# Performance work log

Measured on AMD Instinct MI355X. Metric: run time of the kernel, lower is better.

The kernel has to match this reference:

```python
"""Hybrid diffusion / flow-matching backbone: 4 post-norm (DeepNorm) layers over latent tokens with an un-noised context prefix.

Each layer = [adaLN-modulated parallel token-mixer sub-layer] + [adaLN-modulated squared-ReLU MLP sub-layer].
The token-mixer sub-layer runs three branches on the same normalised, modulated input, all fed by ONE combined input projection:
  A: FNet-style Fourier mixing (real part of a 2-D DFT over (positions, group channels)) on 4 channel groups,
  B: multi-head latent attention (low-rank compressed KV, decoupled 2-D rotary key),
  C: grouped-query attention with per-head RMS-normalised q/k and 2-D axial rotary positions,
each projected to D_MODEL, merged with per-channel sigmoid gates (one per branch), then ONE output projection.
Context tokens share all weights, are modulated by c_ctx, and read only context tokens; latent queries attend in one
softmax to all latent keys plus all context keys.

Inputs: x (BATCH, SEQ, D_MODEL), c (BATCH, D_MODEL), ctx (BATCH, CTX_LEN, D_MODEL), c_ctx (D_MODEL,), per-layer weights
stacked on a leading DEPTH axis. Output: latent stream (BATCH, SEQ, D_MODEL).
"""
import jax, jax.numpy as jnp
from jax import lax

D_MODEL = 1024
BATCH = 8
SEQ = 2048
DEPTH = 4

CTX_LEN = 256
GRID_W = 64
Q_BLOCK = 128
ROPE_THETA = 10000.0
EPS = 1e-6

F_GROUPS = 4
F_GROUP_DIM = 128
F_WIDTH = F_GROUPS * F_GROUP_DIM
MLA_HEADS = 8
MLA_Q_RANK = 256
MLA_KV_RANK = 256
MLA_NOPE_DIM = 64
MLA_ROPE_DIM = 32
MLA_QK_DIM = MLA_NOPE_DIM + MLA_ROPE_DIM
MLA_V_DIM = 64
MLA_WIDTH = MLA_HEADS * MLA_V_DIM
GQA_HEADS = 8
GQA_KV_HEADS = 2
GQA_GROUP = GQA_HEADS // GQA_KV_HEADS
GQA_HEAD_DIM = 64
GQA_WIDTH = GQA_HEADS * GQA_HEAD_DIM
GQA_KV_WIDTH = GQA_KV_HEADS * GQA_HEAD_DIM

N_BRANCHES = 3
D_FF = 4 * D_MODEL
N_MOD = 6

KV_COLS = MLA_KV_RANK + MLA_ROPE_DIM + 2 * GQA_KV_WIDTH
KV_SPLITS = (MLA_KV_RANK, MLA_KV_RANK + MLA_ROPE_DIM, MLA_KV_RANK + MLA_ROPE_DIM + GQA_KV_WIDTH)
REST_SPLITS = (F_WIDTH, F_WIDTH + MLA_Q_RANK, F_WIDTH + MLA_Q_RANK + GQA_WIDTH)
IN_COLS = KV_COLS + F_WIDTH + MLA_Q_RANK + GQA_WIDTH + N_BRANCHES * D_MODEL


def layer_norm(x, g=None, b=None):
    xf = x.astype(jnp.float32)
    mu = xf.mean(-1, keepdims=True)
    var = jnp.square(xf - mu).mean(-1, keepdims=True)
    y = (xf - mu) * lax.rsqrt(var + EPS)
    if g is not None:
        y = y * g.astype(jnp.float32) + b.astype(jnp.float32)
    return y.astype(x.dtype)


def rms_norm(x, g):
    xf = x.astype(jnp.float32)
    y = xf * lax.rsqrt(jnp.square(xf).mean(-1, keepdims=True) + EPS)
    return (y * g.astype(jnp.float32)).astype(x.dtype)


def modulate(x, shift, scale):
    return layer_norm(x) * (1 + scale) + shift


def rope_angles(rows, cols, d_rot):
    n = d_rot // 4
    freqs = ROPE_THETA ** (-jnp.arange(n, dtype=jnp.float32) / n)
    ang = jnp.concatenate([rows[:, None] * freqs, cols[:, None] * freqs], axis=-1)
    return jnp.cos(ang), jnp.sin(ang)


def apply_rope(x, cos, sin):
    x1, x2 = jnp.split(x, 2, axis=-1)
    cos = cos[:, None, :].astype(x.dtype)
    sin = sin[:, None, :].astype(x.dtype)
    return jnp.concatenate([x1 * cos - x2 * sin, x1 * sin + x2 * cos], axis=-1)


def attend(q, k, v):
    """Bidirectional softmax attention swept in Q_BLOCK-query blocks.
    q: (B, S, Hkv, G, dk) pre-scaled; k: (B, T, Hkv, dk); v: (B, T, Hkv, dv) -> (B, S, Hkv*G*dv)."""
    B, S, Hk, G, dk = q.shape
    nb = S // Q_BLOCK
    qb = jnp.moveaxis(q.reshape(B, nb, Q_BLOCK, Hk, G, dk), 1, 0)

    def block(qi):
        s = jnp.einsum("bqkgd,btkd->bkgqt", qi, k).astype(jnp.float32)
        w = jax.nn.softmax(s, axis=-1).astype(v.dtype)
        return jnp.einsum("bkgqt,btkd->bqkgd", w, v)

    o = lax.map(block, qb)
    return jnp.moveaxis(o, 0, 1).reshape(B, S, Hk * G * v.shape[-1])


def fourier_mix(u):
    B, S, _ = u.shape
    ug = u.reshape(B, S, F_GROUPS, F_GROUP_DIM).astype(jnp.float32)
    f = jnp.fft.fft2(ug, axes=(1, 3), norm="ortho").real
    return f.reshape(B, S, F_WIDTH).astype(u.dtype)


def kv_parts(p, lw, rope):
    """Keys/values of the two attention branches from the key/value columns of the combined projection."""
    B, T, _ = p.shape
    c_kv, k_r, k_g, v_g = jnp.split(p[..., :KV_COLS], KV_SPLITS, axis=-1)
    c_kv = rms_norm(c_kv, lw["mla_kv_g"])
    k_nope = (c_kv @ lw["w_uk"]).reshape(B, T, MLA_HEADS, MLA_NOPE_DIM)
    v_m = (c_kv @ lw["w_uv"]).reshape(B, T, MLA_HEADS, MLA_V_DIM)
    k_r = k_r[:, :, None, :]
    k_g = rms_norm(k_g.reshape(B, T, GQA_KV_HEADS, GQA_HEAD_DIM), lw["gqa_k_g"])
    v_g = v_g.reshape(B, T, GQA_KV_HEADS, GQA_HEAD_DIM)
    if rope is not None:
        k_r = apply_rope(k_r, *rope[0])
        k_g = apply_rope(k_g, *rope[1])
    k_m = jnp.concatenate([k_nope, jnp.broadcast_to(k_r, (B, T, MLA_HEADS, MLA_ROPE_DIM))], axis=-1)
    return (k_m, v_m, k_g, v_g)


def mixer(p, kv, lw, rope):
    """Parallel gated token-mixer branches; p: combined projection (B, S, IN_COLS)."""
    B, S, _ = p.shape
    k_m, v_m, k_g, v_g = kv
    f_in, c_q, q_g, gate_logits = jnp.split(p[..., KV_COLS:], REST_SPLITS, axis=-1)
    y_f = fourier_mix(f_in) @ lw["w_fo"]
    q_m = (rms_norm(c_q, lw["mla_q_g"]) @ lw["w_uq"]).reshape(B, S, MLA_HEADS, MLA_QK_DIM)
    q_nope, q_rope = jnp.split(q_m, [MLA_NOPE_DIM], axis=-1)
    q_g = rms_norm(q_g.reshape(B, S, GQA_HEADS, GQA_HEAD_DIM), lw["gqa_q_g"])
    if rope is not None:
        q_rope = apply_rope(q_rope, *rope[0])
        q_g = apply_rope(q_g, *rope[1])
    q_m = jnp.concatenate([q_nope, q_rope], axis=-1)[:, :, :, None, :] * (MLA_QK_DIM ** -0.5)
    y_m = attend(q_m, k_m, v_m) @ lw["w_mo"]
    q_g = q_g.reshape(B, S, GQA_KV_HEADS, GQA_GROUP, GQA_HEAD_DIM) * (GQA_HEAD_DIM ** -0.5)
    y_g = attend(q_g, k_g, v_g) @ lw["w_go"]
    g_f, g_m, g_g = jnp.split(jax.nn.sigmoid(gate_logits + lw["b_gate"]), N_BRANCHES, axis=-1)
    return (g_f * y_f + g_m * y_m + g_g * y_g) @ lw["w_o"]


def sq_relu_mlp(h, lw):
    return jnp.square(jax.nn.relu(h @ lw["w1"])) @ lw["w2"]


def setup_inputs(seed: int = 0) -> dict:
    key = jax.random.key(seed)
    ks = iter(jax.random.split(key, 32))

    def nrm(shape, scale):
        return jax.random.normal(next(ks), shape, jnp.float32) * scale

    def gain(shape):
        return 1.0 + nrm(shape, 0.02)

    L, D = DEPTH, D_MODEL
    beta = (8.0 * DEPTH) ** -0.25
    return {
        "x": nrm((BATCH, SEQ, D), 1.0),
        "c": nrm((BATCH, D), 1.0),
        "ctx": nrm((BATCH, CTX_LEN, D), 1.0),
        "c_ctx": nrm((D,), 1.0),
        "w_ada": nrm((L, D, N_MOD * D), 0.5 * D ** -0.5),
        "b_ada": nrm((L, N_MOD * D), 0.01),
        "w_in": nrm((L, D, IN_COLS), D ** -0.5),
        "b_gate": nrm((L, N_BRANCHES * D), 0.01),
        "mla_q_g": gain((L, MLA_Q_RANK)),
        "mla_kv_g": gain((L, MLA_KV_RANK)),
        "w_uq": nrm((L, MLA_Q_RANK, MLA_HEADS * MLA_QK_DIM), MLA_Q_RANK ** -0.5),
        "w_uk": nrm((L, MLA_KV_RANK, MLA_HEADS * MLA_NOPE_DIM), MLA_KV_RANK ** -0.5),
        "w_uv": nrm((L, MLA_KV_RANK, MLA_HEADS * MLA_V_DIM), MLA_KV_RANK ** -0.5),
        "gqa_q_g": gain((L, GQA_HEAD_DIM)),
        "gqa_k_g": gain((L, GQA_HEAD_DIM)),
        "w_fo": nrm((L, F_WIDTH, D), F_WIDTH ** -0.5),
        "w_mo": nrm((L, MLA_WIDTH, D), MLA_WIDTH ** -0.5),
        "w_go": nrm((L, GQA_WIDTH, D), GQA_WIDTH ** -0.5),
        "w_o": nrm((L, D, D), beta * D ** -0.5),
        "ln1_g": gain((L, D)),
        "ln1_b": nrm((L, D), 0.02),
        "w1": nrm((L, D, D_FF), D ** -0.5),
        "w2": nrm((L, D_FF, D), beta * D_FF ** -0.5),
        "ln2_g": gain((L, D)),
        "ln2_b": nrm((L, D), 0.02),
    }


def reference(x, c, ctx, c_ctx, w_ada, b_ada, w_in, b_gate, mla_q_g, mla_kv_g, w_uq, w_uk, w_uv,
              gqa_q_g, gqa_k_g, w_fo, w_mo, w_go, w_o, ln1_g, ln1_b, w1, w2, ln2_g, ln2_b):
    B, S, D = x.shape
    ROWS = S // GRID_W
    rows = jnp.repeat(jnp.arange(ROWS), GRID_W).astype(jnp.float32)
    cols = jnp.tile(jnp.arange(GRID_W), ROWS).astype(jnp.float32)
    rope = (rope_angles(rows, cols, MLA_ROPE_DIM), rope_angles(rows, cols, GQA_HEAD_DIM))
    alpha = (2.0 * DEPTH) ** 0.25
    xc = ctx
    for l in range(DEPTH):
        last = l == DEPTH - 1
        lw = {
            "w_in": w_in[l], "b_gate": b_gate[l], "mla_q_g": mla_q_g[l], "mla_kv_g": mla_kv_g[l],
            "w_uq": w_uq[l], "w_uk": w_uk[l], "w_uv": w_uv[l], "gqa_q_g": gqa_q_g[l],
            "gqa_k_g": gqa_k_g[l], "w_fo": w_fo[l], "w_mo": w_mo[l], "w_go": w_go[l], "w_o": w_o[l],
            "w1": w1[l], "w2": w2[l],
        }
        mod_x = (jax.nn.silu(c) @ w_ada[l] + b_ada[l])[:, None, :]
        mod_c = (jax.nn.silu(c_ctx) @ w_ada[l] + b_ada[l])[None, None, :]
        sh1, sc1, g1, sh2, sc2, g2 = jnp.split(mod_x, N_MOD, axis=-1)
        csh1, csc1, cg1, csh2, csc2, cg2 = jnp.split(mod_c, N_MOD, axis=-1)

        h_x = modulate(x, sh1, sc1)
        h_c = modulate(xc, csh1, csc1)
        p_x = h_x @ lw["w_in"]
        p_c = h_c @ (lw["w_in"][:, :KV_COLS] if last else lw["w_in"])
        kv_c = kv_parts(p_c, lw, None)
        kv_x = kv_parts(p_x, lw, rope)
        kv_all = (
            jnp.concatenate([kv_c[0], kv_x[0]], axis=1),
            jnp.concatenate([kv_c[1], kv_x[1]], axis=1),
            jnp.concatenate([kv_c[2], kv_x[2]], axis=1),
            jnp.concatenate([kv_c[3], kv_x[3]], axis=1),
        )
        mix_x = mixer(p_x, kv_all, lw, rope)
        x = layer_norm(alpha * x + g1 * mix_x, ln1_g[l], ln1_b[l])
        x = layer_norm(alpha * x + g2 * sq_relu_mlp(modulate(x, sh2, sc2), lw), ln2_g[l], ln2_b[l])

        if not last:
            mix_c = mixer(p_c, kv_c, lw, None)
            xc = layer_norm(alpha * xc + cg1 * mix_c, ln1_g[l], ln1_b[l])
            xc = layer_norm(alpha * xc + cg2 * sq_relu_mlp(modulate(xc, csh2, csc2), lw), ln2_g[l], ln2_b[l])
    return x
```

## Files before the change

### kernel.hip

```cpp
#include <hip/hip_runtime.h>
#include <hip/hip_cooperative_groups.h>
#include <cstdio>
#include <cstdint>
namespace cg = cooperative_groups;

#define LAS __attribute__((address_space(3)))
#define DI __device__ __forceinline__
typedef unsigned short bf16_t;
typedef short bf16x8 __attribute__((ext_vector_type(8)));
typedef short s16x4 __attribute__((ext_vector_type(4)));
typedef float f32x2 __attribute__((ext_vector_type(2)));
typedef float f32x4 __attribute__((ext_vector_type(4)));
typedef float f32x16 __attribute__((ext_vector_type(16)));
typedef unsigned u32x4 __attribute__((ext_vector_type(4)));
typedef unsigned u32x2 __attribute__((ext_vector_type(2)));
typedef __bf16 bf16x2_t __attribute__((ext_vector_type(2)));

#ifndef MK_ONE_LAUNCH
#define MK_ONE_LAUNCH 1
#endif
#ifndef OPQ_MASK
#if MK_ONE_LAUNCH
#define OPQ_MASK 7
#else
// ... 313 lines not shown
        const bool is_v = (!is_q) && (wc >= 2);
        const float* gain = is_q ? inl(F, I_GQG, 64) : inl(F, I_GKG, 64);
        f32x4 gv[2][2];
#pragma unroll
        for (int bj = 0; bj < 2; ++bj) { gv[bj][0] = *(const f32x4*)(gain + 32 * bj + 8 * fq); gv[bj][1] = *(const f32x4*)(gain + 32 * bj + 8 * fq + 4); }
        bf16_t* dst; int ld, colb;
        if (is_q) { dst = (bf16_t*)(ws + WS_QG); ld = 512; colb = ((u.pn - 3) * 4 + wc) * 64; }
        else if (!is_v) { dst = (bf16_t*)(ws + WS_KG); ld = 128; colb = wc * 64; }
        else { dst = (bf16_t*)(ws + WS_VG); ld = 128; colb = (wc - 2) * 64; }
        const bool rope = (row0 < ML);
        const float* rg = (const float*)(ws + WS_ROPEG);
        const float qs = is_q ? QS_GQA : 1.f;
        FOR_AI_M { const int r = row0 + EPI_ROWS(ai, m);
            f32x4 x[2][2];
#pragma unroll
            for (int bj = 0; bj < 2; ++bj) { x[bj][0] = acc[ai][bj][m][0]; x[bj][1] = acc[ai][bj][m][1]; }
            if (!is_v) {
                float s = 0.f;
#pragma unroll
                for (int bj = 0; bj < 2; ++bj)
#pragma unroll
                    for (int n = 0; n < 2; ++n) s += (x[bj][n][0] * x[bj][n][0] + x[bj][n][1] * x[bj][n][1]) + (x[bj][n][2] * x[bj][n][2] + x[bj][n][3] * x[bj][n][3]);
                s += shx(s, 16, fr + 16 * fq); s += shx(s, 32, fr + 16 * fq);
                const float rstd = 1.f / sqrtf(s * (1.f / 64.f) + EPS);
#pragma unroll
                for (int bj = 0; bj < 2; ++bj)
#pragma unroll
                    for (int n = 0; n < 2; ++n) x[bj][n] = x[bj][n] * rstd * gv[bj][n];
                if (rope) {
                    const float* rr = rg + (size_t)(r & 2047) * 64 + 8 * fq;
#pragma unroll
                    for (int n = 0; n < 2; ++n) { const f32x4 cs = *(const f32x4*)(rr + 4 * n), sn = *(const f32x4*)(rr + 32 + 4 * n);
                        const f32x4 x1 = x[0][n], x2 = x[1][n]; x[0][n] = x1 * cs - x2 * sn; x[1][n] = x1 * sn + x2 * cs; }
                }
#pragma unroll
                for (int bj = 0; bj < 2; ++bj)
#pragma unroll
                    for (int n = 0; n < 2; ++n) x[bj][n] = x[bj][n] * qs;
            }
#pragma unroll
            for (int bj = 0; bj < 2; ++bj) *(u32x4*)(dst + (size_t)r * ld + colb + 32 * bj + 8 * fq) = pk8(x[bj][0], x[bj][1]);
            if (m & 1) ROW_FENCE;
        }
    }
};

struct EpiG2 {
    const Frame& F;
    DI void operator()(Acc& acc, const Unit& u, int wr, int wc, int fr, int fq) const {
        unsigned char* ws = F.ws; const int row0 = u.pm * 256;
        const float* ss = (const float*)(ws + (u.job == 0 ? WS_SSKV : WS_SSQ));
        bf16_t* dst; int ld; float sc = 1.f;
        if (u.job == 0) { dst = (bf16_t*)(ws + (u.pn < 2 ? WS_KN : WS_VM)) + (u.pn & 1) * 256; ld = 512; }
        else { dst = (bf16_t*)(ws + WS_QM); ld = 768; sc = QS_MLA; }
        const bool ropet = (u.job == 1 && u.pn == 2);
        const bool rope = ropet && row0 < ML;
        const float* rm = (const float*)(ws + WS_ROPEM) + 4 * fq;
        int colv[2];
#pragma unroll
        for (int bj = 0; bj < 2; ++bj) {
            if (u.job == 0) colv[bj] = EPI_COL8(bj);
            else if (!ropet) { const int c = u.pn * 256 + EPI_COL8(bj); colv[bj] = (c >> 6) * 96 + (c & 63); }
            else { const int c = EPI_COL8(bj); colv[bj] = (c >> 5) * 96 + 64 + (c & 31); }
        }
        FOR_AI_M { const int r = row0 + EPI_ROWS(ai, m);
            const f32x4 s4 = *(const f32x4*)(ss + (size_t)r * 4);
            const float rstd = sc * __builtin_amdgcn_rsqf(((s4[0] + s4[1]) + (s4[2] + s4[3])) * (1.f / 256.f) + EPS);
            f32x4 cs = {1.f, 1.f, 1.f, 1.f}, sn = {0.f, 0.f, 0.f, 0.f};
            if (rope) { const float* rr = rm + (size_t)(r & 2047) * 32; cs = *(const f32x4*)rr; sn = *(const f32x4*)(rr + 16); }
#pragma unroll
            for (int bj = 0; bj < 2; ++bj) {
                const f32x4 x1 = acc[ai][bj][m][0] * rstd, x2 = acc[ai][bj][m][1] * rstd;
                f32x4 a = x1, b = x2;
                if (ropet) { a = x1 * cs - x2 * sn; b = x1 * sn + x2 * cs; }
                *(u32x4*)(dst + (size_t)r * ld + colv[bj]) = pk8(a, b);
            }
            ROW_FENCE;
        }
    }
};

struct EpiDft {
    bf16_t* dst; int zrows, ld;
    DI void operator()(Acc& acc, const Unit& u, int wr, int wc, int fr, int fq) const {
        FOR_AI_M { const int r = u.z * zrows + u.pm * 256 + EPI_ROWS(ai, m);
#pragma unroll
            for (int bj = 0; bj < 2; ++bj) *(u32x4*)(dst + (size_t)r * ld + u.pn * 256 + EPI_COL8(bj)) = pk8(acc[ai][bj][m][0], acc[ai][bj][m][1]); }
    }
};

struct EpiG3 {
    const Frame& F;
    DI void operator()(Acc& acc, const Unit& u, int wr, int wc, int fr, int fq) const {
        const bf16_t* gate = (const bf16_t*)(F.ws + WS_GATE); bf16_t* Y = (bf16_t*)(F.ws + WS_HB);
        const int row0 = u.pm * 256, col0 = u.pn * 256;
        const int s1 = u.seg < 2 ? u.seg + 1 : u.seg;
#pragma unroll
        for (int aim = 0; aim < 4; ++aim) { const int ai = aim >> 1, mb = (aim & 1) * 2;
            u32x4 ga[4][2], gb[4][2];
#pragma unroll
            for (int m = mb; m < mb + 2; ++m)
#pragma unroll
                for (int bj = 0; bj < 2; ++bj) { const size_t o = (size_t)(row0 + EPI_ROWS(ai, m)) * 3072 + col0 + EPI_COL8(bj);
                    ga[m][bj] = *(const u32x4*)(gate + o + u.seg * 1024); if (u.seg < 2) gb[m][bj] = *(const u32x4*)(gate + o + s1 * 1024); }
#pragma unroll
            for (int m = mb; m < mb + 2; ++m) { const int r = row0 + EPI_ROWS(ai, m);
#pragma unroll
                for (int bj = 0; bj < 2; ++bj) {
                    float g0[8]; unpk8(ga[m][bj], g0);
                    if (u.seg < 2) { float g1[8]; unpk8(gb[m][bj], g1);
#pragma unroll
                        for (int e = 0; e < 8; ++e) g0[e] = g0[e] * __builtin_amdgcn_rcpf(fmaxf(g1[e], 1e-20f)); }
#pragma unroll
                    for (int e = 0; e < 4; ++e) { acc[ai][bj][m][0][e] *= g0[e]; acc[ai][bj][m][1][e] *= g0[4 + e]; }
                    if (u.seg == 2) *(u32x4*)(Y + (size_t)r * 1024 + col0 + EPI_COL8(bj)) = pk8(acc[ai][bj][m][0], acc[ai][bj][m][1]);
                }
            }
            ROW_FENCE;
        }
    }
};

struct EpiRes {
    const Frame& F; int which; bool from_input;
    int lnmode;
    DI void operator()(Acc& acc, const Unit& u, int wr, int wc, int fr, int fq) const {
        const int row0 = u.pm * 256, col0 = u.pn * 256;
        const float* g = modp(F, F.l, modrow_of_tile(row0), which) + col0;
        const bool ln = (lnmode != 0) && row0 < ML;
        const float* st = (const float*)(F.ws + (lnmode == 1 ? WS_ST1 : WS_ST2));
        const float* lg = lnmode == 1 ? pin(F, I_LN1G) + F.l * 1024 : pin(F, I_LN2G) + (F.l > 0 ? F.l - 1 : 0) * 1024;
        const float* lb = lnmode == 1 ? pin(F, I_LN1B) + F.l * 1024 : pin(F, I_LN2B) + (F.l > 0 ? F.l - 1 : 0) * 1024;
        {
#pragma unroll
            for (int bj = 0; bj < 2; ++bj) {
                f32x4 gv0 = *(const f32x4*)(g + EPI_COL8(bj)), gv1 = *(const f32x4*)(g + EPI_COL8(bj) + 4);
                f32x4 c0 = {0.f, 0.f, 0.f, 0.f}, c1 = {0.f, 0.f, 0.f, 0.f};
                if (ln) { c0 = *(const f32x4*)(lb + col0 + EPI_COL8(bj)) * ALPHA; c1 = *(const f32x4*)(lb + col0 + EPI_COL8(bj) + 4) * ALPHA; }
#pragma unroll
                for (int ai = 0; ai < 2; ++ai)
#pragma unroll
                    for (int m = 0; m < 4; ++m) { acc[ai][bj][m][0] = acc[ai][bj][m][0] * gv0 + c0; acc[ai][bj][m][1] = acc[ai][bj][m][1] * gv1 + c1; }
            }
        }
        f32x4 la[2][2];
#pragma unroll
        for (int bj = 0; bj < 2; ++bj) {
#pragma unroll
            for (int n = 0; n < 2; ++n) la[bj][n] = (f32x4){ALPHA, ALPHA, ALPHA, ALPHA};
            if (ln) {
#pragma unroll
                for (int n = 0; n < 2; ++n) la[bj][n] = *(const f32x4*)(lg + col0 + EPI_COL8(bj) + 4 * n) * ALPHA; } }
        const float* xib = (from_input ? xin_ptr(F, row0) : xrow_ptr(F, row0)) + col0; float* xob = xrow_ptr(F, row0) + col0;
#pragma unroll
        for (int aim = 0; aim < 8; ++aim) { const int ai = aim >> 2, m = aim & 3;
            f32x4 xa[2][2]; f32x2 sv = {0.f, 1.f};
            if (ln) sv = *(const f32x2*)(st + 2 * (size_t)(row0 + EPI_ROWS(ai, m)));
#pragma unroll
            for (int bj = 0; bj < 2; ++bj) { const float* p = xib + (size_t)EPI_ROWS(ai, m) * D + EPI_COL8(bj); xa[bj][0] = *(const f32x4*)p; xa[bj][1] = *(const f32x4*)(p + 4); }
#pragma unroll
            for (int bj = 0; bj < 2; ++bj) { float* p = xob + (size_t)EPI_ROWS(ai, m) * D + EPI_COL8(bj);
                *(f32x4*)p = ((xa[bj][0] - sv[0]) * sv[1]) * la[bj][0] + acc[ai][bj][m][0];
                *(f32x4*)(p + 4) = ((xa[bj][1] - sv[0]) * sv[1]) * la[bj][1] + acc[ai][bj][m][1]; }
            if (m & 1) ROW_FENCE;
        }
    }
};

struct EpiSlab {
    float* slab;
    DI void operator()(Acc& acc, const Unit& u, int wr, int wc, int fr, int fq) const {
        FOR_AI_M { const int r = u.z * MC + u.pm * 256 + EPI_ROWS(ai, m);
#pragma unroll
            for (int bj = 0; bj < 2; ++bj) { float* o = slab + (size_t)r * 1024 + u.pn * 256 + EPI_COL8(bj);
                *(f32x4*)o = acc[ai][bj][m][0]; *(f32x4*)(o + 4) = acc[ai][bj][m][1]; } }
    }
};

struct EpiW1 {
    const Frame& F;
    DI void operator()(Acc& acc, const Unit& u, int wr, int wc, int fr, int fq) const {
        bf16_t* U = (bf16_t*)(F.ws + WS_U);
        FOR_AI_M { const int r = u.pm * 256 + EPI_ROWS(ai, m);
#pragma unroll
            for (int bj = 0; bj < 2; ++bj) { f32x4 a = acc[ai][bj][m][0], b = acc[ai][bj][m][1];
#pragma unroll
                for (int e = 0; e < 4; ++e) { const float x = fmaxf(a[e], 0.f), y = fmaxf(b[e], 0.f); a[e] = x * x; b[e] = y * y; }
                *(u32x4*)(U + (size_t)r * DFF + u.pn * 256 + EPI_COL8(bj)) = pk8(a, b); } }
    }
};

#define MFMA32(a, b, c) __builtin_amdgcn_mfma_f32_32x32x16_bf16((a), (b), (c), 0, 0, 0)
constexpr int ATT_BUF = 22528;
constexpr int ATT_KR = 9216, ATT_V = 14336;
template <int KIND>
DI void attn_unit(const Frame& F, int qrow0, int head, int ctx_row0, int lat_row0, int ntiles) {
    constexpr int ND = KIND == 0 ? 6 : 4;
    unsigned char* ws = F.ws; LAS unsigned char* lds = F.lds;
    int tid_ = F.tid; asm volatile("" : "+v"(tid_));
    const int tid = tid_ & 511, lane = tid & 63, w = __builtin_amdgcn_readfirstlane(tid >> 6), r32 = lane & 31, h5 = lane >> 5;
    const bf16_t *Kp, *Vp, *Qp; bf16_t* Op; int ldk, ldq, ldo;
    if (KIND == 0) { Kp = (const bf16_t*)(ws + WS_KN) + head * 64; Vp = (const bf16_t*)(ws + WS_VM) + head * 64; ldk = 512; Qp = (const bf16_t*)(ws + WS_QM) + head * 96; ldq = 768;
                     Op = (bf16_t*)(ws + WS_AM) + head * 64; ldo = 512; }
    else { Kp = (const bf16_t*)(ws + WS_KG) + (head >> 2) * 64; Vp = (const bf16_t*)(ws + WS_VG) + (head >> 2) * 64; ldk = 128; Qp = (const bf16_t*)(ws + WS_QG) + head * 64; ldq = 512;
           Op = (bf16_t*)(ws + WS_QG) + head * 64; ldo = 512; }
    const bf16_t* Krp = (const bf16_t*)(ws + WS_KR);
    bf16x8 qf[ND];
    { const bf16_t* qr = Qp + (size_t)(qrow0 + 32 * w + r32) * ldq + 8 * h5;
#pragma unroll
      for (int ds = 0; ds < ND; ++ds) qf[ds] = *(const bf16x8*)(qr + 16 * ds); }
    const int skey = tid >> 3, sch = tid & 7;
    const int skey_r = (tid & 255) >> 2, sch_r = tid & 3;
    const unsigned kdst = skey * 144 + sch * 16;
    const unsigned vdst = ATT_V + (sch >> 2) * 4096 + skey * 64 + (sch & 3) * 16;
    const unsigned rdst = ATT_KR + skey_r * 80 + sch_r * 16;
    u32x4 kreg, vreg, rreg;
#define ATT_KEYROW(t) ((t) < 4 ? ctx_row0 + 64 * (t) : lat_row0 + 64 * ((t) - 4))
#define ATT_LOAD(t) do { const int kr_ = ATT_KEYROW(t); kreg = *(const u32x4*)(Kp + (size_t)(kr_ + skey) * ldk + sch * 8); vreg = *(const u32x4*)(Vp + (size_t)(kr_ + skey) * ldk + sch * 8); \
        if (KIND == 0 && tid < 256) rreg = *(const u32x4*)(Krp + (size_t)(kr_ + skey_r) * 32 + sch_r * 8); } while (0)
#define ATT_STORE(buf) do { LAS unsigned char* b_ = lds + (buf) * ATT_BUF; *(LAS u32x4*)(b_ + kdst) = kreg; *(LAS u32x4*)(b_ + vdst) = vreg; \
        if (KIND == 0 && tid < 256) *(LAS u32x4*)(b_ + rdst) = rreg; } while (0)
    const unsigned kbase = r32 * 144 + h5 * 16, rbase = ATT_KR + r32 * 80 + h5 * 16;
    const unsigned voff = ATT_V + (4 * h5 + ((lane & 15) >> 2)) * 64 + ((lane >> 4) & 1) * 32 + (lane & 3) * 8;
    float mref = 0.f, lsum = 0.f;
    f32x16 o0, o1;
#pragma unroll
    for (int i = 0; i < 16; ++i) { o0[i] = 0.f; o1[i] = 0.f; }
#define ATT_LOADK(t) do { const int kr_ = ATT_KEYROW(t); kreg = *(const u32x4*)(Kp + (size_t)(kr_ + skey) * ldk + sch * 8); \
        if (KIND == 0 && tid < 256) rreg = *(const u32x4*)(Krp + (size_t)(kr_ + skey_r) * 32 + sch_r * 8); } while (0)
#define ATT_LOADV(t) do { const int kr_ = ATT_KEYROW(t); vreg = *(const u32x4*)(Vp + (size_t)(kr_ + skey) * ldk + sch * 8); } while (0)
#define ATT_STOREK(buf) do { LAS unsigned char* b_ = lds + (buf) * ATT_BUF; *(LAS u32x4*)(b_ + kdst) = kreg; if (KIND == 0 && tid < 256) *(LAS u32x4*)(b_ + rdst) = rreg; } while (0)
#define ATT_STOREV(buf) do { LAS unsigned char* b_ = lds + (buf) * ATT_BUF; *(LAS u32x4*)(b_ + vdst) = vreg; } while (0)
#define ATT_KFRAG(buf) do { LAS unsigned char* kq_ = lds + (buf) * ATT_BUF; \
        _Pragma("unroll") for (int ds = 0; ds < ND; ++ds) { \
            const unsigned o_ = ds < 4 ? kbase + ds * 32 : rbase + (ds - 4) * 32; const unsigned p_ = ds < 4 ? 32 * 144 : 32 * 80; \
            kf[0][ds] = *(const LAS bf16x8*)(kq_ + o_); kf[1][ds] = *(const LAS bf16x8*)(kq_ + o_ + p_); } } while (0)
#define ATT_QKM(S0, S1, C) do { \
        _Pragma("unroll") for (int ds = 0; ds < ND; ++ds) { \
            if (ds == 0) { S0 = MFMA32(kf[0][0], qf[0], C); S1 = MFMA32(kf[1][0], qf[0], C); } else { S0 = MFMA32(kf[0][ds], qf[ds], S0); S1 = MFMA32(kf[1][ds], qf[ds], S1); } } } while (0)
#define ATT_VFRAG(dst, vb, kb) do { \
        _Pragma("unroll") for (int s = 0; s < 2; ++s) _Pragma("unroll") for (int db = 0; db < 2; ++db) { \
            const unsigned a_ = voff + db * 4096 + (32 * (kb) + 16 * s) * 64; \
            const s16x4 lo = __builtin_bit_cast(s16x4, __builtin_amdgcn_ds_read_tr16_b64_v4i16((LAS s16x4*)((vb) + a_))); \
            const s16x4 hi = __builtin_bit_cast(s16x4, __builtin_amdgcn_ds_read_tr16_b64_v4i16((LAS s16x4*)((vb) + a_ + 512))); \
            dst[s][db] = __builtin_shufflevector(lo, hi, 0, 1, 2, 3, 4, 5, 6, 7); } } while (0)
    bf16x8 kf[2][ND];
    f32x16 s0, s1, n0, n1, negm;
#pragma unroll
    for (int i = 0; i < 16; ++i) negm[i] = 0.f;
#define ATT_LOADK2(t, KR_, RR_) do { const int kr_ = ATT_KEYROW(t); KR_ = *(const u32x4*)(Kp + (size_t)(kr_ + skey) * ldk + sch * 8); \
        if (KIND == 0 && tid < 256) RR_ = *(const u32x4*)(Krp + (size_t)(kr_ + skey_r) * 32 + sch_r * 8); } while (0)
#define ATT_LOADV2(t, VR_) do { const int kr_ = ATT_KEYROW(t); VR_ = *(const u32x4*)(Vp + (size_t)(kr_ + skey) * ldk + sch * 8); } while (0)
#define ATT_STOREK2(buf, KR_, RR_) do { LAS unsigned char* b_ = lds + (buf) * ATT_BUF; *(LAS u32x4*)(b_ + kdst) = KR_; if (KIND == 0 && tid < 256) *(LAS u32x4*)(b_ + rdst) = RR_; } while (0)
#define ATT_STOREV2(buf, VR_) do { LAS unsigned char* b_ = lds + (buf) * ATT_BUF; *(LAS u32x4*)(b_ + vdst) = VR_; } while (0)
#define ATT_BODY(t, KS, VS, RS, KL, VL, RL, C0, C1, N0, N1) do { \
        const bool more = (t + 1 < ntiles), more2 = (t + 2 < ntiles); \
        if (t + 3 < ntiles) ATT_LOADK2(t + 3, KL, RL); \
        if (more2) ATT_LOADV2(t + 2, VL); \
        LAS unsigned char* kb_ = lds + (t & 1) * ATT_BUF; \
        bf16x8 va[2][2], vb2[2][2]; \
        if (more) ATT_KFRAG((t + 1) & 1); \
        __builtin_amdgcn_sched_barrier(0); \
        if (more) { f32x16 ng_; _Pragma("unroll") for (int i = 0; i < 16; ++i) ng_[i] = -mref; ATT_QKM(N0, N1, ng_); } \
        float psa = 0.f, psb = 0.f; \
        _Pragma("unroll") for (int i = 0; i < 16; ++i) { C0[i] = __builtin_amdgcn_exp2f(C0[i]); C1[i] = __builtin_amdgcn_exp2f(C1[i]); psa += C0[i]; psb += C1[i]; } \
        psa += psb; \
        if (__builtin_expect(__any(psa > BIGP), 0)) { \
            float mx = fmaxf(C0[0], C1[0]); \
            _Pragma("unroll") for (int i = 1; i < 16; ++i) mx = fmaxf(mx, fmaxf(C0[i], C1[i])); \
            { auto rr = __builtin_amdgcn_permlane32_swap(__float_as_uint(mx), __float_as_uint(mx), false, false); mx = fmaxf(__uint_as_float(rr[0]), __uint_as_float(rr[1])); } \
            const float dl = mx > 1.f ? ceilf(__log2f(mx)) : 0.f; const float f = __builtin_amdgcn_exp2f(-dl); \
            mref += dl; lsum *= f; psa *= f; \
            _Pragma("unroll") for (int i = 0; i < 16; ++i) { C0[i] *= f; C1[i] *= f; o0[i] *= f; o1[i] *= f; N0[i] -= dl; N1[i] -= dl; } \
        } \
        lsum += psa; \
        bf16x8 pf[2][2]; \
        _Pragma("unroll") for (int s = 0; s < 2; ++s) { \
            u32x4 a, b; \
            a.x = pk2(C0[8 * s + 0], C0[8 * s + 1]); a.y = pk2(C0[8 * s + 2], C0[8 * s + 3]); a.z = pk2(C0[8 * s + 4], C0[8 * s + 5]); a.w = pk2(C0[8 * s + 6], C0[8 * s + 7]); \
            b.x = pk2(C1[8 * s + 0], C1[8 * s + 1]); b.y = pk2(C1[8 * s + 2], C1[8 * s + 3]); b.z = pk2(C1[8 * s + 4], C1[8 * s + 5]); b.w = pk2(C1[8 * s + 6], C1[8 * s + 7]); \
            pf[0][s] = __builtin_bit_cast(bf16x8, a); pf[1][s] = __builtin_bit_cast(bf16x8, b); \
        } \
        ATT_VFRAG(va, kb_, 0); ATT_VFRAG(vb2, kb_, 1); \
        _Pragma("unroll") for (int s = 0; s < 2; ++s) { o0 = MFMA32(va[s][0], pf[0][s], o0); o1 = MFMA32(va[s][1], pf[0][s], o1); } \
        _Pragma("unroll") for (int s = 0; s < 2; ++s) { o0 = MFMA32(vb2[s][0], pf[1][s], o0); o1 = MFMA32(vb2[s][1], pf[1][s], o1); } \
        __builtin_amdgcn_sched_barrier(0); \
        if (more2) ATT_STOREK2(t & 1, KS, RS); \
        if (more) ATT_STOREV2((t + 1) & 1, VS); \
        asm volatile("s_waitcnt lgkmcnt(0)\n\ts_barrier" ::: "memory"); \
    } while (0)
    constexpr float BIGP = 65536.f;
    u32x4 kreg2, vreg2, rreg2;
    ATT_LOADK(0); ATT_LOADV(0); ATT_STOREK(0); ATT_STOREV(0);
    ATT_LOADK(1); ATT_STOREK(1);
    __syncthreads();
    ATT_LOADK2(2, kreg, rreg); ATT_LOADV2(1, vreg);
    ATT_KFRAG(0); ATT_QKM(s0, s1, negm);
    {
        float mx = fmaxf(s0[0], s1[0]);
#pragma unroll
        for (int i = 1; i < 16; ++i) mx = fmaxf(mx, fmaxf(s0[i], s1[i]));
        { auto rr = __builtin_amdgcn_permlane32_swap(__float_as_uint(mx), __float_as_uint(mx), false, false); mx = fmaxf(__uint_as_float(rr[0]), __uint_as_float(rr[1])); }
        mref = mx;
#pragma unroll
        for (int i = 0; i < 16; ++i) { s0[i] -= mx; s1[i] -= mx; }
    }
    for (int t2 = 0; t2 < ntiles; t2 += 2) {
        { const int t = t2; ATT_BODY(t, kreg, vreg, rreg, kreg2, vreg2, rreg2, s0, s1, n0, n1); }
        { const int t = t2 + 1; ATT_BODY(t, kreg2, vreg2, rreg2, kreg, vreg, rreg, n0, n1, s0, s1); }
    }
    { auto rr = __builtin_amdgcn_permlane32_swap(__float_as_uint(lsum), __float_as_uint(lsum), false, false); lsum = __uint_as_float(rr[0]) + __uint_as_float(rr[1]); }
    const float inv = 1.f / lsum;
    {
        LAS unsigned char* stg = lds + 49152 + w * 4608;
        LAS unsigned char* mine = stg + r32 * 144 + 8 * h5;
#pragma unroll
        for (int g = 0; g < 4; ++g) {
            u32x2 a, b;
            a.x = pk2(o0[4 * g] * inv, o0[4 * g + 1] * inv); a.y = pk2(o0[4 * g + 2] * inv, o0[4 * g + 3] * inv);
            b.x = pk2(o1[4 * g] * inv, o1[4 * g + 1] * inv); b.y = pk2(o1[4 * g + 2] * inv, o1[4 * g + 3] * inv);
            *(LAS u32x2*)(mine + 16 * g) = a; *(LAS u32x2*)(mine + 64 + 16 * g) = b;
        }
        asm volatile("s_waitcnt lgkmcnt(0)" ::: "memory");
        bf16_t* ob = Op + (size_t)(qrow0 + 32 * w) * ldo;
#pragma unroll
        for (int it = 0; it < 4; ++it) { const int row = it * 8 + (lane >> 3), ch = lane & 7;
            const u32x4 v = *(const LAS u32x4*)(stg + row * 144 + ch * 16);
            *(u32x4*)(ob + (size_t)row * ldo + ch * 8) = v; }
    }
#undef ATT_LOADK
#undef ATT_LOADV
#undef ATT_STOREK
#undef ATT_STOREV
#undef ATT_KFRAG
#undef ATT_BODY
#undef ATT_LOADK2
#undef ATT_LOADV2
#undef ATT_STOREK2
#undef ATT_STOREV2
#undef ATT_QKM
#undef ATT_VFRAG
#undef ATT_KEYROW
#undef ATT_LOAD
#undef ATT_STORE
}

DI void wave_sum2(float& a, float& b, int lane) {
#pragma unroll
    for (int o = 1; o < 64; o <<= 1) { const float ta = shx(a, o, lane), tb = shx(b, o, lane); a += ta; b += tb; }
}
DI void ln_row_v(const Frame& F, f32x4 (&v)[4], float* xout, const float* g, const float* b, const float* sh, const float* sc, bf16_t* hout, const float* slab, const float* gres, float* stat = nullptr) {
    if (slab) {
#pragma unroll
        for (int j = 0; j < 4; ++j) { f32x4 a = ((const f32x4*)slab)[F.lane + 64 * j];
#pragma unroll
            for (int z = 1; z < 8; ++z) a += ((const f32x4*)(slab + (size_t)z * MC * 1024))[F.lane + 64 * j];
            v[j] = v[j] * ALPHA + ((const f32x4*)gres)[F.lane + 64 * j] * a; }
    }
    if (g) {
        float s = 0.f, s2 = 0.f;
#pragma unroll
        for (int j = 0; j < 4; ++j) { s += (v[j][0] + v[j][1]) + (v[j][2] + v[j][3]); s2 += (v[j][0] * v[j][0] + v[j][1] * v[j][1]) + (v[j][2] * v[j][2] + v[j][3] * v[j][3]); }
        wave_sum2(s, s2, F.lane);
        const float mean = s * (1.f / D); const float rstd = 1.f / sqrtf(fmaxf(s2 * (1.f / D) - mean * mean, 0.f) + EPS);
        if (stat && F.lane == 0) { f32x2 sv = {mean, rstd}; *(f32x2*)stat = sv; }
#pragma unroll
        for (int j = 0; j < 4; ++j) { const f32x4 gg = ((const f32x4*)g)[F.lane + 64 * j], bb = ((const f32x4*)b)[F.lane + 64 * j];
            v[j] = (v[j] - mean) * rstd * gg + bb; if (xout) ((f32x4*)xout)[F.lane + 64 * j] = v[j]; }
    }
    if (hout) {
        float s = 0.f, s2 = 0.f;
#pragma unroll
        for (int j = 0; j < 4; ++j) { s += (v[j][0] + v[j][1]) + (v[j][2] + v[j][3]); s2 += (v[j][0] * v[j][0] + v[j][1] * v[j][1]) + (v[j][2] * v[j][2] + v[j][3] * v[j][3]); }
        wave_sum2(s, s2, F.lane);
        const float mean = s * (1.f / D); const float rstd = 1.f / sqrtf(fmaxf(s2 * (1.f / D) - mean * mean, 0.f) + EPS);
#pragma unroll
        for (int j = 0; j < 4; ++j) { const f32x4 hh = ((const f32x4*)sh)[F.lane + 64 * j], cc = ((const f32x4*)sc)[F.lane + 64 * j];
            const f32x4 o = (v[j] - mean) * rstd * (cc + 1.f) + hh; u32x2 wv; wv.x = pk2(o[0], o[1]); wv.y = pk2(o[2], o[3]);
            ((u32x2*)hout)[F.lane + 64 * j] = wv; }
    }
}
DI void ln_load(const Frame& F, const float* xin, f32x4 (&v)[4]) {
    const f32x4* xr = (const f32x4*)xin + F.lane;
#pragma unroll
    for (int j = 0; j < 4; ++j) v[j] = xr[64 * j];
}
DI void ln_row(const Frame& F, const float* xin, float* xout, const float* g, const float* b, const float* sh, const float* sc, bf16_t* hout, const float* slab = nullptr, const float* gres = nullptr) {
    f32x4 v[4]; ln_load(F, xin, v);
    ln_row_v(F, v, xout, g, b, sh, sc, hout, slab, gres);
}

DI int srcmap(int kind, int n) {
    switch (kind) {
    case 0: {
        if (n < 256) return n;
        if (n < 512) return 1056 + (n - 256);
        if (n < 768) { const int c = n - 512, slot = (c & 127) >> 5, d = 32 * (c >> 7) + (c & 31); return slot < 2 ? 288 + slot * 64 + d : 416 + (slot - 2) * 64 + d; }
        if (n < 1280) { const int t = (n - 768) >> 8, c = (n - 768) & 255, slot = (c & 127) >> 5, d = 32 * (c >> 7) + (c & 31); return 1312 + (4 * t + slot) * 64 + d; }
        return 1824 + (n - 1280); }
    case 1: { const int half = (n & 7) >> 2, i = 4 * (n >> 3) + (n & 3); return 256 + half * 16 + i; }
    case 2: {
        if (n < 512) return (n >> 6) * 96 + (n & 63);
        const int c = n - 512, hd = c >> 5, j = c & 31, half = (j & 7) >> 2, i = 4 * (j >> 3) + (j & 3); return hd * 96 + 64 + half * 16 + i; }
    default: return n;
    }
}
DI void conv_item(const float* W, int K, int ld, int kind, const float* gain, bf16_t* WT, int item, int nblk, LAS float* scr, int lane) {
    const int kb = item / nblk, nb = item % nblk, k0 = 64 * kb, n0 = 32 * nb;
    const int sc_ = srcmap(kind, n0 + (lane & 31));
    float wv[32];
#pragma unroll
    for (int i = 0; i < 32; ++i) wv[i] = W[(size_t)(k0 + 2 * i + (lane >> 5)) * ld + sc_];
    if (gain) {
#pragma unroll
        for (int i = 0; i < 32; ++i) wv[i] *= gain[k0 + 2 * i + (lane >> 5)];
    }
#pragma unroll
    for (int i = 0; i < 32; ++i) scr[(2 * i + (lane >> 5)) * 33 + (lane & 31)] = wv[i];
    asm volatile("s_waitcnt lgkmcnt(0)" ::: "memory");
    const int c = lane & 7;
#pragma unroll
    for (int j = 0; j < 4; ++j) { const int n = (lane >> 3) + 8 * j; const LAS float* s = scr + (8 * c) * 33 + n;
        u32x4 o; o.x = pk2(s[0 * 33], s[1 * 33]); o.y = pk2(s[2 * 33], s[3 * 33]); o.z = pk2(s[4 * 33], s[5 * 33]); o.w = pk2(s[6 * 33], s[7 * 33]);
        *(u32x4*)(WT + (size_t)(n0 + n) * K + k0 + 8 * c) = o; }
    asm volatile("s_waitcnt lgkmcnt(0)" ::: "memory");
}
template <int Q0, int Q1>
DI void convert_weights(const Frame& F, int l, int crank, int ncu) {
    LAS float* scr = (LAS float*)(F.lds + F.wave * 16384);
    unsigned char* W = F.ws + WS_W;
    const int gw = crank * 8 + F.wave, NGW = ncu * 8;
    const float* w_in = pin(F, I_WIN) + (size_t)l * D * INC;
    struct It { const float* src; int K, ld, kind, N; const float* gain; size_t dst; };
    const It its[11] = {
        {w_in, 1024, INC, 0, NIN, nullptr, W_IN},
        {w_in, 1024, INC, 1, 32, nullptr, W_KR},
        {pin(F, I_WUK) + (size_t)l * 256 * 512, 256, 512, 9, 512, pin(F, I_MKVG) + l * 256, W_UKV},
        {pin(F, I_WUV) + (size_t)l * 256 * 512, 256, 512, 9, 512, pin(F, I_MKVG) + l * 256, W_UKV + 512 * 256 * 2},
        {pin(F, I_WUQ) + (size_t)l * 256 * 768, 256, 768, 2, 768, pin(F, I_MQG) + l * 256, W_UQ},
        {pin(F, I_WFO) + (size_t)l * 512 * 1024, 512, 1024, 9, 1024, nullptr, W_FO},
        {pin(F, I_WMO) + (size_t)l * 512 * 1024, 512, 1024, 9, 1024, nullptr, W_MO},
        {pin(F, I_WGO) + (size_t)l * 512 * 1024, 512, 1024, 9, 1024, nullptr, W_GO},
        {pin(F, I_WO) + (size_t)l * 1024 * 1024, 1024, 1024, 9, 1024, nullptr, W_O},
        {pin(F, I_W1) + (size_t)l * 1024 * 4096, 1024, 4096, 9, 4096, nullptr, W_1},
        {pin(F, I_W2) + (size_t)l * 4096 * 1024, 4096, 1024, 9, 1024, nullptr, W_2}};
    int base = 0;
#pragma unroll
    for (int q = Q0; q < Q1; ++q) {
        const int nblk = its[q].N / 32, nit = (its[q].K / 64) * nblk;
        int first = (gw - base) % NGW; if (first < 0) first += NGW;
        for (int it = first; it < nit; it += NGW) conv_item(its[q].src, its[q].K, its[q].ld, its[q].kind, its[q].gain, (bf16_t*)(W + its[q].dst), it, nblk, scr, F.lane);
        base = (base + nit) % NGW;
    }
}
DI void fold_fourier(const Frame& F, int l, int crank, int ncu) {
    __syncthreads();
    LAS float* u = (LAS float*)F.lds;
    LAS float* T = (LAS float*)(F.lds + 32768);
    if (F.tid < 128) T[F.tid] = cospif((float)F.tid * (1.f / 64.f));
    const float* w_in = pin(F, I_WIN) + (size_t)l * D * INC;
    bf16_t* WT = (bf16_t*)(F.ws + WS_W + W_T);
    for (int item = crank; item < 256; item += ncu) {
        const int g = item >> 6, k0 = (item & 63) * 16;
        __syncthreads();
        for (int e = F.tid; e < 16 * 128; e += 512) { const int kk = e >> 7, c = e & 127; u[kk * 129 + c] = w_in[(size_t)(k0 + kk) * INC + 544 + g * 128 + c]; }
        __syncthreads();
        const int kk = F.tid & 15, grp = F.tid >> 4;
        float a[8];
#pragma unroll
        for (int o = 0; o < 8; ++o) a[o] = 0.f;
        for (int c = 0; c < 128; ++c) { const float uv = u[kk * 129 + c];
#pragma unroll
            for (int o = 0; o < 8; ++o) { const int mcs = grp * 8 + o, mm = mcs >> 1, cs = mcs & 1; a[o] += uv * T[(mm * c - 32 * cs) & 127]; } }
#pragma unroll
        for (int o = 0; o < 8; ++o) { const int mcs = grp * 8 + o; unsigned short hv = (unsigned short)(pk2(a[o], 0.f) & 0xffffu); WT[(size_t)(g * 256 + mcs) * 1024 + k0 + kk] = hv; }
    }
    __syncthreads();
}
DI void krope_phase(const Frame& F, int crank, int ncu) {
    const bf16_t* H = (const bf16_t*)(F.ws + WS_HB); const bf16_t* Wk = (const bf16_t*)(F.ws + WS_W + W_KR); bf16_t* KR = (bf16_t*)(F.ws + WS_KR);
    const float* rm = (const float*)(F.ws + WS_ROPEM);
    const int r32 = F.lane & 31, h5 = F.lane >> 5, w = F.wave;
    LAS float* part = (LAS float*)F.lds;
    for (int it = crank; it < MT / 32; it += ncu) {
        const int row0 = it * 32;
        f32x16 acc;
#pragma unroll
// ... 350 lines not shown
```

Baseline: 4.820 ms.

## Software-pipeline attention PV matmul one tile behind with triple-buffered V in LDS

Restructures the attention inner loop so the P·V MFMAs for tile t-1 run in the same iteration as the QK^T of tile t+1 and the softmax of tile t. V tiles get their own triple-buffered LDS region, K fragments are loaded per sub-block instead of held in registers, the prefetch distance shrinks to a single register set, and iglp_opt scheduling hints are added. The aim is to overlap exp/softmax VALU work with MFMA work and reduce register pressure, at the cost of more LDS, an extra trailing PV and barrier, and more complex buffer indexing. A separate small change hides the epilogue row offset behind an opaque zero to alter address code generation.

```diff
diff --git a/kernel.hip b/kernel.hip
--- a/kernel.hip
+++ b/kernel.hip
@@ -489,14 +489,15 @@
 #pragma unroll
                 for (int n = 0; n < 2; ++n) la[bj][n] = *(const f32x4*)(lg + col0 + EPI_COL8(bj) + 4 * n) * ALPHA; } }
         const float* xib = (from_input ? xin_ptr(F, row0) : xrow_ptr(F, row0)) + col0; float* xob = xrow_ptr(F, row0) + col0;
+        int oz_ = 0; asm volatile("" : "+v"(oz_));
 #pragma unroll
         for (int aim = 0; aim < 8; ++aim) { const int ai = aim >> 2, m = aim & 3;
             f32x4 xa[2][2]; f32x2 sv = {0.f, 1.f};
-            if (ln) sv = *(const f32x2*)(st + 2 * (size_t)(row0 + EPI_ROWS(ai, m)));
-#pragma unroll
-            for (int bj = 0; bj < 2; ++bj) { const float* p = xib + (size_t)EPI_ROWS(ai, m) * D + EPI_COL8(bj); xa[bj][0] = *(const f32x4*)p; xa[bj][1] = *(const f32x4*)(p + 4); }
-#pragma unroll
-            for (int bj = 0; bj < 2; ++bj) { float* p = xob + (size_t)EPI_ROWS(ai, m) * D + EPI_COL8(bj);
+            if (ln) sv = *(const f32x2*)(st + 2 * (size_t)(row0 + EPI_ROWS(ai, m) + oz_));
+#pragma unroll
+            for (int bj = 0; bj < 2; ++bj) { const float* p = xib + (size_t)(EPI_ROWS(ai, m) + oz_) * D + EPI_COL8(bj); xa[bj][0] = *(const f32x4*)p; xa[bj][1] = *(const f32x4*)(p + 4); }
+#pragma unroll
+            for (int bj = 0; bj < 2; ++bj) { float* p = xob + (size_t)(EPI_ROWS(ai, m) + oz_) * D + EPI_COL8(bj);
                 *(f32x4*)p = ((xa[bj][0] - sv[0]) * sv[1]) * la[bj][0] + acc[ai][bj][m][0];
                 *(f32x4*)(p + 4) = ((xa[bj][1] - sv[0]) * sv[1]) * la[bj][1] + acc[ai][bj][m][1]; }
             if (m & 1) ROW_FENCE;
@@ -528,8 +529,8 @@
 };
 
 #define MFMA32(a, b, c) __builtin_amdgcn_mfma_f32_32x32x16_bf16((a), (b), (c), 0, 0, 0)
-constexpr int ATT_BUF = 22528;
-constexpr int ATT_KR = 9216, ATT_V = 14336;
+constexpr int ATT_KBUF = 14336;
+constexpr int ATT_KR = 9216, ATT_VB = 28672, ATT_VBUF = 8192, ATT_OST = 57344;
 template <int KIND>
 DI void attn_unit(const Frame& F, int qrow0, int head, int ctx_row0, int lat_row0, int ntiles) {
     constexpr int ND = KIND == 0 ? 6 : 4;
@@ -549,56 +550,46 @@
     const int skey = tid >> 3, sch = tid & 7;
     const int skey_r = (tid & 255) >> 2, sch_r = tid & 3;
     const unsigned kdst = skey * 144 + sch * 16;
-    const unsigned vdst = ATT_V + (sch >> 2) * 4096 + skey * 64 + (sch & 3) * 16;
+    const unsigned vdst = (sch >> 2) * 4096 + skey * 64 + (sch & 3) * 16;
     const unsigned rdst = ATT_KR + skey_r * 80 + sch_r * 16;
     u32x4 kreg, vreg, rreg;
 #define ATT_KEYROW(t) ((t) < 4 ? ctx_row0 + 64 * (t) : lat_row0 + 64 * ((t) - 4))
-#define ATT_LOAD(t) do { const int kr_ = ATT_KEYROW(t); kreg = *(const u32x4*)(Kp + (size_t)(kr_ + skey) * ldk + sch * 8); vreg = *(const u32x4*)(Vp + (size_t)(kr_ + skey) * ldk + sch * 8); \
-        if (KIND == 0 && tid < 256) rreg = *(const u32x4*)(Krp + (size_t)(kr_ + skey_r) * 32 + sch_r * 8); } while (0)
-#define ATT_STORE(buf) do { LAS unsigned char* b_ = lds + (buf) * ATT_BUF; *(LAS u32x4*)(b_ + kdst) = kreg; *(LAS u32x4*)(b_ + vdst) = vreg; \
-        if (KIND == 0 && tid < 256) *(LAS u32x4*)(b_ + rdst) = rreg; } while (0)
     const unsigned kbase = r32 * 144 + h5 * 16, rbase = ATT_KR + r32 * 80 + h5 * 16;
-    const unsigned voff = ATT_V + (4 * h5 + ((lane & 15) >> 2)) * 64 + ((lane >> 4) & 1) * 32 + (lane & 3) * 8;
+    const unsigned voff = (4 * h5 + ((lane & 15) >> 2)) * 64 + ((lane >> 4) & 1) * 32 + (lane & 3) * 8;
     float mref = 0.f, lsum = 0.f;
     f32x16 o0, o1;
 #pragma unroll
     for (int i = 0; i < 16; ++i) { o0[i] = 0.f; o1[i] = 0.f; }
-#define ATT_LOADK(t) do { const int kr_ = ATT_KEYROW(t); kreg = *(const u32x4*)(Kp + (size_t)(kr_ + skey) * ldk + sch * 8); \
-        if (KIND == 0 && tid < 256) rreg = *(const u32x4*)(Krp + (size_t)(kr_ + skey_r) * 32 + sch_r * 8); } while (0)
-#define ATT_LOADV(t) do { const int kr_ = ATT_KEYROW(t); vreg = *(const u32x4*)(Vp + (size_t)(kr_ + skey) * ldk + sch * 8); } while (0)
-#define ATT_STOREK(buf) do { LAS unsigned char* b_ = lds + (buf) * ATT_BUF; *(LAS u32x4*)(b_ + kdst) = kreg; if (KIND == 0 && tid < 256) *(LAS u32x4*)(b_ + rdst) = rreg; } while (0)
-#define ATT_STOREV(buf) do { LAS unsigned char* b_ = lds + (buf) * ATT_BUF; *(LAS u32x4*)(b_ + vdst) = vreg; } while (0)
-#define ATT_KFRAG(buf) do { LAS unsigned char* kq_ = lds + (buf) * ATT_BUF; \
-        _Pragma("unroll") for (int ds = 0; ds < ND; ++ds) { \
-            const unsigned o_ = ds < 4 ? kbase + ds * 32 : rbase + (ds - 4) * 32; const unsigned p_ = ds < 4 ? 32 * 144 : 32 * 80; \
-            kf[0][ds] = *(const LAS bf16x8*)(kq_ + o_); kf[1][ds] = *(const LAS bf16x8*)(kq_ + o_ + p_); } } while (0)
-#define ATT_QKM(S0, S1, C) do { \
-        _Pragma("unroll") for (int ds = 0; ds < ND; ++ds) { \
-            if (ds == 0) { S0 = MFMA32(kf[0][0], qf[0], C); S1 = MFMA32(kf[1][0], qf[0], C); } else { S0 = MFMA32(kf[0][ds], qf[ds], S0); S1 = MFMA32(kf[1][ds], qf[ds], S1); } } } while (0)
+#define ATT_QK1(S, buf, kb, C) do { LAS unsigned char* kq_ = lds + (buf) * ATT_KBUF + (kb) * 32 * 144; LAS unsigned char* kr_ = lds + (buf) * ATT_KBUF + (kb) * 32 * 80; \
+        bf16x8 kf_[ND]; \
+        _Pragma("unroll") for (int ds = 0; ds < ND; ++ds) kf_[ds] = ds < 4 ? *(const LAS bf16x8*)(kq_ + kbase + ds * 32) : *(const LAS bf16x8*)(kr_ + rbase + (ds - 4) * 32); \
+        _Pragma("unroll") for (int ds = 0; ds < ND; ++ds) { if (ds == 0) S = MFMA32(kf_[0], qf[0], C); else S = MFMA32(kf_[ds], qf[ds], S); } } while (0)
+#define ATT_QKM(S0, S1, buf, C) do { ATT_QK1(S0, buf, 0, C); ATT_QK1(S1, buf, 1, C); } while (0)
 #define ATT_VFRAG(dst, vb, kb) do { \
         _Pragma("unroll") for (int s = 0; s < 2; ++s) _Pragma("unroll") for (int db = 0; db < 2; ++db) { \
             const unsigned a_ = voff + db * 4096 + (32 * (kb) + 16 * s) * 64; \
             const s16x4 lo = __builtin_bit_cast(s16x4, __builtin_amdgcn_ds_read_tr16_b64_v4i16((LAS s16x4*)((vb) + a_))); \
             const s16x4 hi = __builtin_bit_cast(s16x4, __builtin_amdgcn_ds_read_tr16_b64_v4i16((LAS s16x4*)((vb) + a_ + 512))); \
             dst[s][db] = __builtin_shufflevector(lo, hi, 0, 1, 2, 3, 4, 5, 6, 7); } } while (0)
-    bf16x8 kf[2][ND];
-    f32x16 s0, s1, n0, n1, negm;
-#pragma unroll
-    for (int i = 0; i < 16; ++i) negm[i] = 0.f;
+#define ATT_PV(PF, vb) do { \
+        { bf16x8 va[2][2]; ATT_VFRAG(va, vb, 0); \
+          _Pragma("unroll") for (int s = 0; s < 2; ++s) { o0 = MFMA32(va[s][0], PF[0][s], o0); o1 = MFMA32(va[s][1], PF[0][s], o1); } } \
+        { bf16x8 vb2[2][2]; ATT_VFRAG(vb2, vb, 1); \
+          _Pragma("unroll") for (int s = 0; s < 2; ++s) { o0 = MFMA32(vb2[s][0], PF[1][s], o0); o1 = MFMA32(vb2[s][1], PF[1][s], o1); } } } while (0)
+    bf16x8 pfa[2][2], pfb[2][2];
+    f32x16 s0, s1, n0, n1;
 #define ATT_LOADK2(t, KR_, RR_) do { const int kr_ = ATT_KEYROW(t); KR_ = *(const u32x4*)(Kp + (size_t)(kr_ + skey) * ldk + sch * 8); \
         if (KIND == 0 && tid < 256) RR_ = *(const u32x4*)(Krp + (size_t)(kr_ + skey_r) * 32 + sch_r * 8); } while (0)
 #define ATT_LOADV2(t, VR_) do { const int kr_ = ATT_KEYROW(t); VR_ = *(const u32x4*)(Vp + (size_t)(kr_ + skey) * ldk + sch * 8); } while (0)
-#define ATT_STOREK2(buf, KR_, RR_) do { LAS unsigned char* b_ = lds + (buf) * ATT_BUF; *(LAS u32x4*)(b_ + kdst) = KR_; if (KIND == 0 && tid < 256) *(LAS u32x4*)(b_ + rdst) = RR_; } while (0)
-#define ATT_STOREV2(buf, VR_) do { LAS unsigned char* b_ = lds + (buf) * ATT_BUF; *(LAS u32x4*)(b_ + vdst) = VR_; } while (0)
-#define ATT_BODY(t, KS, VS, RS, KL, VL, RL, C0, C1, N0, N1) do { \
+#define ATT_STOREK2(buf, KR_, RR_) do { LAS unsigned char* b_ = lds + (buf) * ATT_KBUF; *(LAS u32x4*)(b_ + kdst) = KR_; if (KIND == 0 && tid < 256) *(LAS u32x4*)(b_ + rdst) = RR_; } while (0)
+#define ATT_STOREV2(vsl, VR_) do { *(LAS u32x4*)(lds + ATT_VB + (vsl) + vdst) = VR_; } while (0)
+#define ATT_BODY(t, KS, VS, RS, KL, VL, RL, C0, C1, N0, N1, PFN, PFP) do { \
         const bool more = (t + 1 < ntiles), more2 = (t + 2 < ntiles); \
-        if (t + 3 < ntiles) ATT_LOADK2(t + 3, KL, RL); \
-        if (more2) ATT_LOADV2(t + 2, VL); \
-        LAS unsigned char* kb_ = lds + (t & 1) * ATT_BUF; \
-        bf16x8 va[2][2], vb2[2][2]; \
-        if (more) ATT_KFRAG((t + 1) & 1); \
-        __builtin_amdgcn_sched_barrier(0); \
-        if (more) { f32x16 ng_; _Pragma("unroll") for (int i = 0; i < 16; ++i) ng_[i] = -mref; ATT_QKM(N0, N1, ng_); } \
+        if (more2) ATT_LOADK2(t + 2, KS, RS); \
+        if (more) ATT_LOADV2(t + 1, VS); \
+        __builtin_amdgcn_iglp_opt(2); \
+        if (more) { f32x16 ng_; _Pragma("unroll") for (int i = 0; i < 16; ++i) ng_[i] = -mref; ATT_QKM(N0, N1, (t + 1) & 1, ng_); } \
+        if (t > 0) ATT_PV(PFP, lds + ATT_VB + (vs_c == 0 ? 2 * ATT_VBUF : vs_c - ATT_VBUF)); \
         float psa = 0.f, psb = 0.f; \
         _Pragma("unroll") for (int i = 0; i < 16; ++i) { C0[i] = __builtin_amdgcn_exp2f(C0[i]); C1[i] = __builtin_amdgcn_exp2f(C1[i]); psa += C0[i]; psb += C1[i]; } \
         psa += psb; \
@@ -611,28 +602,25 @@
             _Pragma("unroll") for (int i = 0; i < 16; ++i) { C0[i] *= f; C1[i] *= f; o0[i] *= f; o1[i] *= f; N0[i] -= dl; N1[i] -= dl; } \
         } \
         lsum += psa; \
-        bf16x8 pf[2][2]; \
         _Pragma("unroll") for (int s = 0; s < 2; ++s) { \
             u32x4 a, b; \
             a.x = pk2(C0[8 * s + 0], C0[8 * s + 1]); a.y = pk2(C0[8 * s + 2], C0[8 * s + 3]); a.z = pk2(C0[8 * s + 4], C0[8 * s + 5]); a.w = pk2(C0[8 * s + 6], C0[8 * s + 7]); \
             b.x = pk2(C1[8 * s + 0], C1[8 * s + 1]); b.y = pk2(C1[8 * s + 2], C1[8 * s + 3]); b.z = pk2(C1[8 * s + 4], C1[8 * s + 5]); b.w = pk2(C1[8 * s + 6], C1[8 * s + 7]); \
-            pf[0][s] = __builtin_bit_cast(bf16x8, a); pf[1][s] = __builtin_bit_cast(bf16x8, b); \
+            PFN[0][s] = __builtin_bit_cast(bf16x8, a); PFN[1][s] = __builtin_bit_cast(bf16x8, b); \
         } \
-        ATT_VFRAG(va, kb_, 0); ATT_VFRAG(vb2, kb_, 1); \
-        _Pragma("unroll") for (int s = 0; s < 2; ++s) { o0 = MFMA32(va[s][0], pf[0][s], o0); o1 = MFMA32(va[s][1], pf[0][s], o1); } \
-        _Pragma("unroll") for (int s = 0; s < 2; ++s) { o0 = MFMA32(vb2[s][0], pf[1][s], o0); o1 = MFMA32(vb2[s][1], pf[1][s], o1); } \
         __builtin_amdgcn_sched_barrier(0); \
         if (more2) ATT_STOREK2(t & 1, KS, RS); \
-        if (more) ATT_STOREV2((t + 1) & 1, VS); \
+        if (more) ATT_STOREV2((vs_c == 2 * ATT_VBUF ? 0 : vs_c + ATT_VBUF), VS); \
         asm volatile("s_waitcnt lgkmcnt(0)\n\ts_barrier" ::: "memory"); \
+        vs_c = (vs_c == 2 * ATT_VBUF ? 0 : vs_c + ATT_VBUF); \
     } while (0)
     constexpr float BIGP = 65536.f;
-    u32x4 kreg2, vreg2, rreg2;
-    ATT_LOADK(0); ATT_LOADV(0); ATT_STOREK(0); ATT_STOREV(0);
-    ATT_LOADK(1); ATT_STOREK(1);
+    int vs_c = 0;
+    ATT_LOADK2(0, kreg, rreg); ATT_LOADV2(0, vreg);
+    ATT_STOREK2(0, kreg, rreg); ATT_STOREV2(0, vreg);
+    ATT_LOADK2(1, kreg, rreg); ATT_STOREK2(1, kreg, rreg);
     __syncthreads();
-    ATT_LOADK2(2, kreg, rreg); ATT_LOADV2(1, vreg);
-    ATT_KFRAG(0); ATT_QKM(s0, s1, negm);
+    { f32x16 z_; _Pragma("unroll") for (int i = 0; i < 16; ++i) z_[i] = 0.f; ATT_QKM(s0, s1, 0, z_); }
     {
         float mx = fmaxf(s0[0], s1[0]);
 #pragma unroll
@@ -643,13 +631,14 @@
         for (int i = 0; i < 16; ++i) { s0[i] -= mx; s1[i] -= mx; }
     }
     for (int t2 = 0; t2 < ntiles; t2 += 2) {
-        { const int t = t2; ATT_BODY(t, kreg, vreg, rreg, kreg2, vreg2, rreg2, s0, s1, n0, n1); }
-        { const int t = t2 + 1; ATT_BODY(t, kreg2, vreg2, rreg2, kreg, vreg, rreg, n0, n1, s0, s1); }
-    }
+        { const int t = t2; ATT_BODY(t, kreg, vreg, rreg, kreg, vreg, rreg, s0, s1, n0, n1, pfa, pfb); }
+        { const int t = t2 + 1; ATT_BODY(t, kreg, vreg, rreg, kreg, vreg, rreg, n0, n1, s0, s1, pfb, pfa); }
+    }
+    ATT_PV(pfb, lds + ATT_VB + (vs_c == 0 ? 2 * ATT_VBUF : vs_c - ATT_VBUF));
     { auto rr = __builtin_amdgcn_permlane32_swap(__float_as_uint(lsum), __float_as_uint(lsum), false, false); lsum = __uint_as_float(rr[0]) + __uint_as_float(rr[1]); }
     const float inv = 1.f / lsum;
     {
-        LAS unsigned char* stg = lds + 49152 + w * 4608;
+        LAS unsigned char* stg = lds + ATT_OST + w * 4608;
         LAS unsigned char* mine = stg + r32 * 144 + 8 * h5;
 #pragma unroll
         for (int g = 0; g < 4; ++g) {
@@ -665,11 +654,13 @@
             const u32x4 v = *(const LAS u32x4*)(stg + row * 144 + ch * 16);
             *(u32x4*)(ob + (size_t)row * ldo + ch * 8) = v; }
     }
+    asm volatile("s_waitcnt lgkmcnt(0)\n\ts_barrier" ::: "memory");
+#undef ATT_PV
 #undef ATT_LOADK
 #undef ATT_LOADV
 #undef ATT_STOREK
 #undef ATT_STOREV
-#undef ATT_KFRAG
+#undef ATT_QK1
 #undef ATT_BODY
 #undef ATT_LOADK2
 #undef ATT_LOADV2
```

After: 4.794 ms. No clear change (-0.5%).
